# Optimization experiments

Measured on AMD Instinct MI355X. Metric: run time of the kernel, lower is better.

## Reference

```python
"""Two-layer hybrid bidirectional encoder trunk (parallel head groups: differential attention + multi-head latent attention, then SwiGLU FFN), applied with the same weights to two request batches.

Inputs:  x_prompt (BATCH, SEQ, D_MODEL), x_sample (DEC_BATCH, DEC_SEQ, D_MODEL), plus per-layer weights stacked over DEPTH.
Outputs: (y_prompt (BATCH, SEQ, D_MODEL), y_sample (DEC_BATCH, DEC_SEQ, D_MODEL)).
"""
import math
import jax, jax.numpy as jnp
from jax import lax

D_MODEL = 1024
BATCH = 16
SEQ = 2048
DEPTH = 2
DEC_BATCH = 32
DEC_SEQ = 2048

DIFF_HEADS = 4
DIFF_DH = 64
DIFF_DV = 2 * DIFF_DH
DIFF_WIDTH = DIFF_HEADS * DIFF_DV
MLA_HEADS = 4
MLA_NOPE = 128
MLA_ROPE = 64
MLA_V = 128
Q_LORA = 256
KV_LORA = 128
MLA_WIDTH = MLA_HEADS * MLA_V
MIX_WIDTH = DIFF_WIDTH + MLA_WIDTH
IN_COLS = 3 * DIFF_WIDTH + Q_LORA + KV_LORA + MLA_ROPE
D_FF = ((8 * D_MODEL + 3 * 256 - 1) // (3 * 256)) * 256
ROPE_THETA = 10000.0
Q_BLOCK = 128
EPS = 1e-6


def _rms(x, g):
    xf = x.astype(jnp.float32)
    y = xf * lax.rsqrt(jnp.mean(xf * xf, axis=-1, keepdims=True) + EPS)
    return (y * g.astype(jnp.float32)).astype(x.dtype)


def _rope(x, pos):
    d = x.shape[-1]
    half = d // 2
    inv = 1.0 / (ROPE_THETA ** (jnp.arange(half, dtype=jnp.float32) * 2.0 / d))
    ang = pos.astype(jnp.float32)[:, None] * inv[None, :]
    cos = jnp.cos(ang)[None, :, None, :]
    sin = jnp.sin(ang)[None, :, None, :]
    xf = x.astype(jnp.float32)
    x1, x2 = xf[..., :half], xf[..., half:]
    out = jnp.concatenate([x1 * cos - x2 * sin, x2 * cos + x1 * sin], axis=-1)
    return out.astype(x.dtype)


def _to_blocks(t):
    b, s = t.shape[:2]
    return t.reshape((b, s // Q_BLOCK, Q_BLOCK) + t.shape[2:]).swapaxes(0, 1)


def _from_blocks(t):
    nb, b, qb = t.shape[:3]
    return t.swapaxes(0, 1).reshape((b, nb * qb) + t.shape[3:])


def _diff_attention(q, k, v, lam, subln_g, lam_init):
    b, s = q.shape[:2]
    q = q.reshape(b, s, DIFF_HEADS, 2, DIFF_DH)
    k = k.reshape(b, s, DIFF_HEADS, 2, DIFF_DH)
    scale = DIFF_DH ** -0.5

    def blk(qb):
        sc = jnp.einsum('bqhcd,bkhcd->bhcqk', qb, k).astype(jnp.float32) * scale
        p = jax.nn.softmax(sc, axis=-1)
        a = p[:, :, 0] - lam * p[:, :, 1]
        return jnp.einsum('bhqk,bkhe->bqhe', a.astype(v.dtype), v)

    o = _from_blocks(lax.map(blk, _to_blocks(q)))
    o = _rms(o, subln_g) * (1.0 - lam_init)
    return o.reshape(b, s, DIFF_WIDTH)


def _mla_attention(q_nope, q_pe, k_nope, k_pe, v):
    b, s = q_nope.shape[:2]
    scale = (MLA_NOPE + MLA_ROPE) ** -0.5

    def blk(qs):
        qn, qp = qs
        sc = (jnp.einsum('bqhd,bkhd->bhqk', qn, k_nope)
              + jnp.einsum('bqhr,bkr->bhqk', qp, k_pe)).astype(jnp.float32) * scale
        p = jax.nn.softmax(sc, axis=-1)
        return jnp.einsum('bhqk,bkhd->bqhd', p.astype(v.dtype), v)

    o = _from_blocks(lax.map(blk, (_to_blocks(q_nope), _to_blocks(q_pe))))
    return o.reshape(b, s, MLA_WIDTH)


def _layer(x, pos, l, attn_norm, w_in, lam_q1, lam_k1, lam_q2, lam_k2, diff_subln,
           q_a_norm, w_q_b, kv_a_norm, w_kv_b, w_o, ffn_norm, w_gate, w_up, w_down):
    b, s, _ = x.shape
    h = _rms(x, attn_norm[l])
    z = h @ w_in[l]
    o1 = DIFF_WIDTH
    o2 = o1 + DIFF_WIDTH
    o3 = o2 + DIFF_WIDTH
    o4 = o3 + Q_LORA
    o5 = o4 + KV_LORA
    dq = _rope(z[..., :o1].reshape(b, s, 2 * DIFF_HEADS, DIFF_DH), pos)
    dk = _rope(z[..., o1:o2].reshape(b, s, 2 * DIFF_HEADS, DIFF_DH), pos)
    dv = z[..., o2:o3].reshape(b, s, DIFF_HEADS, DIFF_DV)
    c_q = z[..., o3:o4]
    c_kv = z[..., o4:o5]
    k_pe = z[..., o5:]

    lam_init = 0.8 - 0.6 * math.exp(-0.3 * l)
    lam = (jnp.exp(jnp.sum(lam_q1[l].astype(jnp.float32) * lam_k1[l].astype(jnp.float32)))
           - jnp.exp(jnp.sum(lam_q2[l].astype(jnp.float32) * lam_k2[l].astype(jnp.float32)))
           + lam_init)
    y_diff = _diff_attention(dq, dk, dv, lam, diff_subln[l], lam_init)

    qh = (_rms(c_q, q_a_norm[l]) @ w_q_b[l]).reshape(b, s, MLA_HEADS, MLA_NOPE + MLA_ROPE)
    q_nope = qh[..., :MLA_NOPE]
    q_pe = _rope(qh[..., MLA_NOPE:], pos)
    kvh = (_rms(c_kv, kv_a_norm[l]) @ w_kv_b[l]).reshape(b, s, MLA_HEADS, MLA_NOPE + MLA_V)
    k_nope = kvh[..., :MLA_NOPE]
    v = kvh[..., MLA_NOPE:]
    k_pe = _rope(k_pe[:, :, None, :], pos)[:, :, 0, :]
    y_mla = _mla_attention(q_nope, q_pe, k_nope, k_pe, v)

    x = x + jnp.concatenate([y_diff, y_mla], axis=-1) @ w_o[l]

    h = _rms(x, ffn_norm[l])
    x = x + (jax.nn.silu(h @ w_gate[l]) * (h @ w_up[l])) @ w_down[l]
    return x


def _trunk(x, attn_norm, w_in, lam_q1, lam_k1, lam_q2, lam_k2, diff_subln,
           q_a_norm, w_q_b, kv_a_norm, w_kv_b, w_o, ffn_norm, w_gate, w_up, w_down, final_norm):
    pos = jnp.arange(x.shape[1], dtype=jnp.int32)
    for l in range(DEPTH):
        x = _layer(x, pos, l, attn_norm, w_in, lam_q1, lam_k1, lam_q2, lam_k2, diff_subln,
                   q_a_norm, w_q_b, kv_a_norm, w_kv_b, w_o, ffn_norm, w_gate, w_up, w_down)
    return _rms(x, final_norm)


def setup_inputs(seed: int = 0) -> dict:
    key = jax.random.key(seed)
    ks = jax.random.split(key, 20)
    f32 = jnp.float32

    def w(k, shape, fan_in):
        return jax.random.normal(k, shape, f32) * (fan_in ** -0.5)

    def gain(k, shape):
        return 1.0 + 0.05 * jax.random.normal(k, shape, f32)

    return {
        "x_prompt": jax.random.normal(ks[0], (BATCH, SEQ, D_MODEL), f32),
        "x_sample": jax.random.normal(ks[1], (DEC_BATCH, DEC_SEQ, D_MODEL), f32),
        "attn_norm": gain(ks[2], (DEPTH, D_MODEL)),
        "w_in": w(ks[3], (DEPTH, D_MODEL, IN_COLS), D_MODEL),
        "lam_q1": 0.1 * jax.random.normal(ks[4], (DEPTH, DIFF_DH), f32),
        "lam_k1": 0.1 * jax.random.normal(ks[5], (DEPTH, DIFF_DH), f32),
        "lam_q2": 0.1 * jax.random.normal(ks[6], (DEPTH, DIFF_DH), f32),
        "lam_k2": 0.1 * jax.random.normal(ks[7], (DEPTH, DIFF_DH), f32),
        "diff_subln": gain(ks[8], (DEPTH, DIFF_DV)),
        "q_a_norm": gain(ks[9], (DEPTH, Q_LORA)),
        "w_q_b": w(ks[10], (DEPTH, Q_LORA, MLA_HEADS * (MLA_NOPE + MLA_ROPE)), Q_LORA),
        "kv_a_norm": gain(ks[11], (DEPTH, KV_LORA)),
        "w_kv_b": w(ks[12], (DEPTH, KV_LORA, MLA_HEADS * (MLA_NOPE + MLA_V)), KV_LORA),
        "w_o": w(ks[13], (DEPTH, MIX_WIDTH, D_MODEL), MIX_WIDTH),
        "ffn_norm": gain(ks[14], (DEPTH, D_MODEL)),
        "w_gate": w(ks[15], (DEPTH, D_MODEL, D_FF), D_MODEL),
        "w_up": w(ks[16], (DEPTH, D_MODEL, D_FF), D_MODEL),
        "w_down": w(ks[17], (DEPTH, D_FF, D_MODEL), D_FF),
        "final_norm": gain(ks[18], (D_MODEL,)),
    }


def reference(x_prompt, x_sample, attn_norm, w_in, lam_q1, lam_k1, lam_q2, lam_k2, diff_subln,
              q_a_norm, w_q_b, kv_a_norm, w_kv_b, w_o, ffn_norm, w_gate, w_up, w_down, final_norm):
    y_prompt = _trunk(x_prompt, attn_norm, w_in, lam_q1, lam_k1, lam_q2, lam_k2, diff_subln,
                      q_a_norm, w_q_b, kv_a_norm, w_kv_b, w_o, ffn_norm, w_gate, w_up, w_down, final_norm)
    y_sample = _trunk(x_sample, attn_norm, w_in, lam_q1, lam_k1, lam_q2, lam_k2, diff_subln,
                      q_a_norm, w_q_b, kv_a_norm, w_kv_b, w_o, ffn_norm, w_gate, w_up, w_down, final_norm)
    return (y_prompt, y_sample)
```

## Files before the change

kernel.hip:

```cpp
#include <hip/hip_runtime.h>
#include <hip/hip_cooperative_groups.h>
#include <cstdio>
#include <cstdint>
namespace cg = cooperative_groups;
#ifndef PG8_SP2
#define PG8_SP2 true
#endif
#ifndef PG8_ALIGN
#define PG8_ALIGN true
#endif
__device__ __forceinline__ int ltid() { int t = threadIdx.x; asm volatile("" : "+v"(t)); return t; }
namespace pg8 {
#define PG8_LAS __attribute__((address_space(3)))
typedef unsigned short bf16_t;
typedef short bf16x8 __attribute__((ext_vector_type(8)));
typedef float f32x4 __attribute__((ext_vector_type(4)));
typedef unsigned u32x4 __attribute__((ext_vector_type(4)));
constexpr int BM = 256, BK = 64, HALF = 128, HTB = HALF * BK * 2  , STAGE_BYTES = 8 * HTB, NXCD = 8, WGM = 8;

__host__ __device__ __forceinline__ int lds_byte(int r, int c) { const int st = (r >> 4) * 2 + (c >> 5), rr = r & 15, cc = c & 31, ob = rr * 64 + cc * 2; return st * 1024 + (ob ^ (((ob >> 9) & 1) << 5)); }
__host__ __device__ __forceinline__ void stage_rc(int b, int& R, int& C) { const int st = b / 1024, sb = b % 1024, swz = sb ^ (((sb >> 9) & 1) << 5); R = (st >> 1) * 16 + swz / 64; C = (st & 1) * 32 + (swz % 64) / 2; }
__host__ __device__ __forceinline__ int perm32(int rho) { const int n = rho >> 4, i = rho & 15; return 8 * (i >> 2) + 4 * n + (i & 3); }

struct Unit { int pm, pn; };
// ... 440 lines not shown
    SWAIT(); SWRITE(1); __syncthreads();
#pragma unroll 1
    for (int j = 1; j + 1 < NT; j += 2) {
        SBAR(); do { if constexpr (VAR != 3) qkt<DQK>(pB0, pB1, K_lds + SHM_K, qr, r32, hi, -m_reg); else { pB0 = f32x16{}; pB1 = f32x16{}; } } while (0);
        do { if constexpr (VAR != 1) finishSM(pA0, pA1, alA, l_reg, pa0, pa1, pa2, pa3); else finishLite(pA0, pA1, pa0, pa1, pa2, pa3); } while (0); SBAR();
        SLOAD(TK(j + 1)); SBAR();
        do { if constexpr (VAR != 2) pv_d0(o, vb0, pa0, pa1, pa2, pa3); } while (0); do { if constexpr (VAR != 1) partialSM(pB0, pB1, m_reg, mnB, alB, false); else { mnB = m_reg; alB = 1.f; } } while (0);
        __syncthreads(); SWAIT(); SWRITE(0);
        RESC(alB); __syncthreads();
        SBAR(); do { if constexpr (VAR != 3) qkt<DQK>(pA0, pA1, K_lds, qr, r32, hi, -m_reg); else { pA0 = f32x16{}; pA1 = f32x16{}; } } while (0);
        do { if constexpr (VAR != 1) finishSM(pB0, pB1, alB, l_reg, pa0, pa1, pa2, pa3); else finishLite(pB0, pB1, pa0, pa1, pa2, pa3); } while (0); SBAR();
        SLOAD(TK(j + 2)); SBAR();
        do { if constexpr (VAR != 2) pv_d0(o, vb0 + SHM_V, pa0, pa1, pa2, pa3); } while (0); do { if constexpr (VAR != 1) partialSM(pA0, pA1, m_reg, mnA, alA, false); else { mnA = m_reg; alA = 1.f; } } while (0);
        __syncthreads(); SWAIT(); SWRITE(1);
        RESC(alA); __syncthreads();
    }
    SBAR(); do { if constexpr (VAR != 3) qkt<DQK>(pB0, pB1, K_lds + SHM_K, qr, r32, hi, -m_reg); else { pB0 = f32x16{}; pB1 = f32x16{}; } } while (0);
    do { if constexpr (VAR != 1) finishSM(pA0, pA1, alA, l_reg, pa0, pa1, pa2, pa3); else finishLite(pA0, pA1, pa0, pa1, pa2, pa3); } while (0); SBAR();
    do { if constexpr (VAR != 2) pv_d0(o, vb0, pa0, pa1, pa2, pa3); } while (0); do { if constexpr (VAR != 1) partialSM(pB0, pB1, m_reg, mnB, alB, false); else { mnB = m_reg; alB = 1.f; } } while (0);
    __syncthreads(); RESC(alB);
    do { if constexpr (VAR != 1) finishSM(pB0, pB1, alB, l_reg, pa0, pa1, pa2, pa3); else finishLite(pB0, pB1, pa0, pa1, pa2, pa3); } while (0); SBAR();
    do { if constexpr (VAR != 2) pv_d0(o, vb0 + SHM_V, pa0, pa1, pa2, pa3); } while (0);
    if (hi == 0) li_l[r32] = l_reg; asm volatile("s_waitcnt lgkmcnt(0)" ::: "memory");
#pragma unroll
    for (int r = 0; r < 16; ++r) rli[r] = __builtin_amdgcn_rcpf(li_l[crow(r, hi)]);
#undef SLOAD
#undef SWRITE
#undef SWAIT
#undef RESC
}

template <int DQK, int ldq, int ldk, int ldv, int VAR, bool MQA>
__device__ __forceinline__ void attn_core1(const bf16_t* __restrict__ Qb, const bf16_t* __restrict__ Kh,
                                           const bf16_t* __restrict__ Vh, char* lds, f32x16 (&o)[4], float (&rli)[16], int rot) {
    constexpr int ND = DQK / 16, KROWB = DQK * 2, SHM_K = 64 * KROWB, NKC = DQK / 64, CPR = DQK / 8;
    const int tid = ltid(), wid = tid >> 6, lane = tid & 63, r32 = lane & 31, hi = lane >> 5;
    char* V_lds = lds + LDS_V; char* K_lds = lds + LDS_K;
    float* ws = (float*)(lds + LDS_WS) + wid * 64; float* li_l = ws; float* al_l = ws + 32;
    float m_reg = 0.f, l_reg = 0;
#pragma unroll
    for (int d = 0; d < 4; ++d) o[d] = f32x16{};
    bf16x8 qr[ND];
    const bf16_t* Qw = MQA ? Qb + (size_t)((wid & 1) * 32 + r32) * ldq + (wid >> 1) * DQK + hi * 8 : Qb + (size_t)(wid * 32 + r32) * ldq + hi * 8;
#pragma unroll
    for (int d0 = 0; d0 < ND; ++d0) qr[d0] = *reinterpret_cast<const bf16x8*>(Qw + d0 * 16);
    const int sr = tid >> 4, sc = (tid & 15) * 8, vst0 = v_st(sr, sc), vst1 = v_st(32 + sr, sc);
    int kg_off[NKC], kl_off[NKC];
#pragma unroll
    for (int i = 0; i < NKC; ++i) { const int cid = tid + 512 * i, kr = cid / CPR, kc = cid % CPR; kg_off[i] = kr * ldk + kc * 8; kl_off[i] = kr * KROWB + ((kc * 16) ^ (((kr >> 1) & 7) << 4)); }
    const int vb0 = (int)(uintptr_t)V_lds + v_rd_base(lane);
    bf16x8 vs0, vs1, ks[NKC];
#define SLOAD(k0) do { if constexpr (VAR == 4) break; vs0 = *reinterpret_cast<const bf16x8*>(&Vh[(size_t)((k0) + sr) * ldv + sc]); vs1 = *reinterpret_cast<const bf16x8*>(&Vh[(size_t)((k0) + 32 + sr) * ldv + sc]); \
    _Pragma("unroll") for (int i_ = 0; i_ < NKC; ++i_) ks[i_] = *reinterpret_cast<const bf16x8*>(&Kh[(size_t)(k0) * ldk + kg_off[i_]]); } while (0)
#define SWRITE(b) do { if constexpr (VAR == 4) break; *(bf16x8*)(V_lds + (b) * SHM_V + vst0) = vs0; *(bf16x8*)(V_lds + (b) * SHM_V + vst1) = vs1; \
    _Pragma("unroll") for (int i_ = 0; i_ < NKC; ++i_) *(bf16x8*)(K_lds + (b) * SHM_K + kl_off[i_]) = ks[i_]; } while (0)
#define SWAIT() asm volatile("s_waitcnt vmcnt(0)" ::: "memory")
#define RESC(a) do { if (__any((a) < 1.f)) { if (hi == 0) al_l[r32] = (a); asm volatile("s_waitcnt lgkmcnt(0)" ::: "memory"); \
    _Pragma("unroll") for (int d = 0; d < 4; ++d) _Pragma("unroll") for (int r = 0; r < 16; ++r) o[d][r] *= al_l[crow(r, hi)]; } } while (0)
    f32x16 p0, p1; float mn, al; bf16x8 pa0, pa1, pa2, pa3; constexpr int NT = SEQ / KVBLK;
    __syncthreads();
    SLOAD(TK(0)); SWAIT(); SWRITE(0); SLOAD(TK(1)); __syncthreads();
#pragma unroll 1
    for (int j = 0; j < NT; ++j) {
        const int cur = j & 1;
        SBAR(); do { if constexpr (VAR != 3) qkt<DQK>(p0, p1, K_lds + cur * SHM_K, qr, r32, hi, -m_reg); else { p0 = f32x16{}; p1 = f32x16{}; } } while (0);
        if (j + 1 < NT) { SWAIT(); SWRITE(cur ^ 1); }
        if (j + 2 < NT) SLOAD(TK(j + 2));
        SBAR();
        do { if constexpr (VAR != 1) partialSM(p0, p1, m_reg, mn, al, j == 0); else { mn = m_reg; al = 1.f; } } while (0); RESC(al);
        do { if constexpr (VAR != 1) finishSM(p0, p1, al, l_reg, pa0, pa1, pa2, pa3); else finishLite(p0, p1, pa0, pa1, pa2, pa3); } while (0); SBAR();
        do { if constexpr (VAR != 2) pv_d0(o, vb0 + cur * SHM_V, pa0, pa1, pa2, pa3); } while (0);
        __syncthreads();
    }
    if (hi == 0) li_l[r32] = l_reg; asm volatile("s_waitcnt lgkmcnt(0)" ::: "memory");
#pragma unroll
    for (int r = 0; r < 16; ++r) rli[r] = __builtin_amdgcn_rcpf(li_l[crow(r, hi)]);
#undef SLOAD
#undef SWRITE
#undef SWAIT
#undef RESC
}


template <int DQK, int ldq, int ldk, int ldv, int VAR, bool MQA>
__device__ __forceinline__ void attn_core1d(const bf16_t* __restrict__ Qb, const bf16_t* __restrict__ Kh,
                                            const bf16_t* __restrict__ Vh, char* lds, f32x16 (&o)[4], float (&rli)[16], int rot) {
    constexpr int ND = DQK / 16, KROWB = DQK * 2, SHM_K = 64 * KROWB, NKP = SHM_K / 8192;
    const int tid = ltid(), wid = tid >> 6, lane = tid & 63, r32 = lane & 31, hi = lane >> 5;
    const int widu = __builtin_amdgcn_readfirstlane(wid);
    char* V_lds = lds + LDS_V; char* K_lds = lds + LDS_K;
    float* ws = (float*)(lds + LDS_WS) + wid * 64; float* li_l = ws; float* al_l = ws + 32;
    float m_reg = 0.f, l_reg = 0;
#pragma unroll
    for (int d = 0; d < 4; ++d) o[d] = f32x16{};
    bf16x8 qr[ND];
    const bf16_t* Qw = MQA ? Qb + (size_t)((wid & 1) * 32 + r32) * ldq + (wid >> 1) * DQK + hi * 8 : Qb + (size_t)(wid * 32 + r32) * ldq + hi * 8;
#pragma unroll
    for (int d0 = 0; d0 < ND; ++d0) qr[d0] = *reinterpret_cast<const bf16x8*>(Qw + d0 * 16);
    int kgo[NKP], vgo[2];
#pragma unroll
    for (int i = 0; i < NKP; ++i) { const int b = (widu + 8 * i) * 1024 + 16 * lane, kr = b / KROWB, cs = (b % KROWB) >> 4, c = (cs & ~7) | ((cs & 7) ^ ((kr >> 1) & 7)); kgo[i] = kr * ldk + c * 8; }
#pragma unroll
    for (int i = 0; i < 2; ++i) { const int b = (widu + 8 * i) * 1024 + 16 * lane, st = b >> 9, w2 = (b & 511) >> 1, kk = (st >> 2) * 8 + (w2 >> 5), k = (kk & ~0xC) | ((kk & 4) << 1) | ((kk & 8) >> 1), c = (st & 3) * 32 + (w2 & 31); vgo[i] = k * ldv + c; }
    const int vb0 = (int)(uintptr_t)V_lds + v_rd_base(lane);
    PG8_LAS unsigned char* lds3 = (PG8_LAS unsigned char*)lds;
#define DMA(k0, buf) do { if constexpr (VAR == 4) break; \
    _Pragma("unroll") for (int i_ = 0; i_ < NKP; ++i_) __builtin_amdgcn_global_load_lds((const unsigned*)(Kh + (size_t)(k0) * ldk + kgo[i_]), (PG8_LAS unsigned*)(lds3 + LDS_K + (buf) * SHM_K + (widu + 8 * i_) * 1024), 16, 0, 0); \
    _Pragma("unroll") for (int i_ = 0; i_ < 2; ++i_) __builtin_amdgcn_global_load_lds((const unsigned*)(Vh + (size_t)(k0) * ldv + vgo[i_]), (PG8_LAS unsigned*)(lds3 + LDS_V + (buf) * SHM_V + (widu + 8 * i_) * 1024), 16, 0, 0); } while (0)
#define RESC(a) do { if (__any((a) < 1.f)) { if (hi == 0) al_l[r32] = (a); asm volatile("s_waitcnt lgkmcnt(0)" ::: "memory"); \
    _Pragma("unroll") for (int d = 0; d < 4; ++d) _Pragma("unroll") for (int r = 0; r < 16; ++r) o[d][r] *= al_l[crow(r, hi)]; } } while (0)
    f32x16 p0, p1; float mn, al; bf16x8 pa0, pa1, pa2, pa3; constexpr int NT = SEQ / KVBLK;
    __syncthreads();
    DMA(TK(0), 0); asm volatile("s_waitcnt vmcnt(0)" ::: "memory"); __syncthreads();
#pragma unroll 1
    for (int j = 0; j < NT; ++j) {
        const int cur = j & 1;
        if (j + 1 < NT) DMA(TK(j + 1), cur ^ 1);
        SBAR(); do { if constexpr (VAR != 3) qkt<DQK>(p0, p1, K_lds + cur * SHM_K, qr, r32, hi, -m_reg); else { p0 = f32x16{}; p1 = f32x16{}; } } while (0);
        do { if constexpr (VAR != 1) partialSM(p0, p1, m_reg, mn, al, j == 0); else { mn = m_reg; al = 1.f; } } while (0); RESC(al);
        do { if constexpr (VAR != 1) finishSM(p0, p1, al, l_reg, pa0, pa1, pa2, pa3); else finishLite(p0, p1, pa0, pa1, pa2, pa3); } while (0); SBAR();
        do { if constexpr (VAR != 2) pv_d0(o, vb0 + cur * SHM_V, pa0, pa1, pa2, pa3); } while (0);
        asm volatile("s_waitcnt vmcnt(0)" ::: "memory");
        __syncthreads();
    }
    if (hi == 0) li_l[r32] = l_reg; asm volatile("s_waitcnt lgkmcnt(0)" ::: "memory");
#pragma unroll
    for (int r = 0; r < 16; ++r) rli[r] = __builtin_amdgcn_rcpf(li_l[crow(r, hi)]);
#undef DMA
#undef RESC
}
__device__ __forceinline__ bf16_t f2bf(float x) { return (bf16_t)(cvtpk(x, x) & 0xffffu); }
}

struct AttnPtrs { const bf16_t *Qd, *Kd, *Vd, *Qm, *Km, *Vm; bf16_t* AO; float* stash; const float* subln; float lam_init; };

template <int VAR> __device__ __forceinline__ void mla_unit(const AttnPtrs& P, int seq, int qb64, char* lds) {
    const int tid = ltid(), wid = tid >> 6, lane = tid & 63, r32 = lane & 31, hi = lane >> 5;
    const size_t rowq = (size_t)seq * SEQ + qb64 * 64, rowk = (size_t)seq * SEQ;
    att::f32x16 o[4]; float rli[16];
    att::attn_core1d<192, 768, 192, 192, VAR, true>(P.Qm + rowq * 768, P.Km + rowk * 192, P.Km + rowk * 192, lds, o, rli, (qb64 & 7) * 4);
    bf16_t* Ow = P.AO + (rowq + (wid & 1) * 32 + 4 * hi) * 1024 + 512 + (wid >> 1) * 128 + r32;
#pragma unroll
    for (int r = 0; r < 16; ++r) { bf16_t* pr = Ow + ((r & 3) + 8 * (r >> 2)) * 1024; asm volatile("" : "+v"(pr));
#pragma unroll
        for (int d0 = 0; d0 < 4; ++d0) pr[d0 * 32] = att::f2bf(o[d0][r] * rli[r]); }
}

template <int VAR> __device__ __forceinline__ void diff_unit(const AttnPtrs& P, int seq, int h, int qb, float lam, char* lds) {
    const int tid = ltid(), wid = tid >> 6, lane = tid & 63, r32 = lane & 31, hi = lane >> 5;
    const size_t rowq = (size_t)seq * SEQ + qb * 256, rowk = (size_t)seq * SEQ;
    float* st = P.stash + (size_t)blockIdx.x * 32768 + tid * 64;
    att::f32x16 o[4]; float rli[16];
    att::attn_core1d<64, 512, 512, 512, VAR, false>(P.Qd + rowq * 512 + (2 * h) * 64, P.Kd + rowk * 512 + (2 * h) * 64, P.Vd + rowk * 512 + h * 128, lds, o, rli, qb * 4);
#pragma unroll
    for (int d0 = 0; d0 < 4; ++d0)
#pragma unroll
        for (int r = 0; r < 16; r += 4) *(f32x4*)(st + d0 * 16 + r) = (f32x4){o[d0][r] * rli[r], o[d0][r + 1] * rli[r + 1], o[d0][r + 2] * rli[r + 2], o[d0][r + 3] * rli[r + 3]};
    att::attn_core1d<64, 512, 512, 512, VAR, false>(P.Qd + rowq * 512 + (2 * h + 1) * 64, P.Kd + rowk * 512 + (2 * h + 1) * 64, P.Vd + rowk * 512 + h * 128, lds, o, rli, qb * 4);
    float g[4];
#pragma unroll
    for (int d0 = 0; d0 < 4; ++d0) g[d0] = P.subln[d0 * 32 + r32] * (1.0f - P.lam_init);
    bf16_t* Ow = P.AO + (rowq + wid * 32 + 4 * hi) * 1024 + h * 128 + r32;
#pragma unroll
    for (int r = 0; r < 16; ++r) {
        float y[4], s = 0.f;
#pragma unroll
        for (int d0 = 0; d0 < 4; ++d0) { y[d0] = st[d0 * 16 + r] - lam * (o[d0][r] * rli[r]); s += y[d0] * y[d0]; }
        s += __shfl_xor(s, 1); s += __shfl_xor(s, 2); s += __shfl_xor(s, 4); s += __shfl_xor(s, 8); s += __shfl_xor(s, 16);
        const float rn = __builtin_amdgcn_rsqf(s * (1.0f / 128.0f) + EPS);
        bf16_t* pr = Ow + ((r & 3) + 8 * (r >> 2)) * 1024; asm volatile("" : "+v"(pr));
#pragma unroll
        for (int d0 = 0; d0 < 4; ++d0) pr[d0 * 32] = att::f2bf(y[d0] * rn * g[d0]);
    }
}

enum { W_IN = 0, W_Q, W_KV, W_O, W_GU, W_D };
__device__ __forceinline__ int map_in(int p) {
    const int pn = p >> 8, bj = (p >> 7) & 1, wc = (p >> 5) & 3, i = p & 31;
    if (pn < 4) return pn * 256 + wc * 64 + bj * 32 + i;
    if (pn < 7) return p;
    if (bj == 0) return wc < 3 ? 1792 + wc * 32 + i : 1920 + i;
    return wc == 0 ? 1888 + i : (wc == 3 ? 1952 + i : -1);
}
__device__ __forceinline__ int map_q(int p) {
    const int pn = p >> 8, bj = (p >> 7) & 1, wc = (p >> 5) & 3, i = p & 31;
    if (pn < 2) return (2 * pn + bj) * 192 + wc * 32 + i;
    return wc * 192 + 128 + bj * 32 + i;
}
__device__ __forceinline__ void prep_item(const float* W, const float* W2, const float* gain, int K, int ldw, int which, bf16_t* dst, int item, int nkb, float* tile) {
    const int tid = ltid(), pb = item / nkb, kb = item % nkb, p0 = pb * 64, k0 = kb * 64;
    const int pp = tid & 63, p = p0 + pp; int lc = p; const float* src = W;
    if (which == W_IN) lc = map_in(p);
    else if (which == W_Q) lc = map_q(p);
    else if (which == W_GU) { lc = (p >> 8) * 128 + (p & 127); if ((p >> 7) & 1) src = W2; }
#pragma unroll
    for (int i = 0; i < 8; ++i) { const int kk = (tid >> 6) + 8 * i; float v = 0.f;
        if (lc >= 0) { v = src[(size_t)(k0 + kk) * ldw + lc]; if (gain) v *= gain[k0 + kk]; }
        tile[kk * 65 + pp] = v; }
    __syncthreads();
    const int pr = tid >> 3, kc = (tid & 7) * 8; const float* s = tile + kc * 65 + pr;
    u32x4 o; o.x = cvt_pk_bf16(s[0], s[65]); o.y = cvt_pk_bf16(s[130], s[195]); o.z = cvt_pk_bf16(s[260], s[325]); o.w = cvt_pk_bf16(s[390], s[455]);
    *(u32x4*)(dst + (size_t)(p0 + pr) * K + k0 + kc) = o;
    __syncthreads();
}

__device__ __forceinline__ void prep_qkv_item(const float* Wq, const float* gq, const float* Wkv, const float* gkv, bf16_t* dst, int item, float* tile) {
    const int tid = ltid(), pb = item / 6, kb = item % 6, p0 = pb * 64, k0 = kb * 64;
    const int pp = tid & 63, p = p0 + pp;
    const bool isq = p0 < 768; const bool live = isq ? (kb < 4) : (kb >= 4);
    const float* src = isq ? Wq : Wkv; const float* gain = isq ? gq : gkv; const int ldw = isq ? 768 : 1024, kof = isq ? 0 : 256, lc = isq ? map_q(p) : p - 768;
#pragma unroll
    for (int i = 0; i < 8; ++i) { const int kk = (tid >> 6) + 8 * i; float v = 0.f;
        if (live) v = src[(size_t)(k0 + kk - kof) * ldw + lc] * gain[k0 + kk - kof];
        tile[kk * 65 + pp] = v; }
    __syncthreads();
    const int pr = tid >> 3, kc = (tid & 7) * 8; const float* t = tile + kc * 65 + pr;
    u32x4 o; o.x = cvt_pk_bf16(t[0], t[65]); o.y = cvt_pk_bf16(t[130], t[195]); o.z = cvt_pk_bf16(t[260], t[325]); o.w = cvt_pk_bf16(t[390], t[455]);
    *(u32x4*)(dst + (size_t)(p0 + pr) * 384 + k0 + kc) = o;
    __syncthreads();
}

__device__ __forceinline__ void absorb_qk(const float* Wqb_all, const float* gq_all, const float* Wkvb_all, const float* gkv_all, unsigned char* ws, int t) {
    const int kb = t & 31, j = (t >> 5) & 127, h = (t >> 12) & 3, l = t >> 14;
    const float* Wqb = Wqb_all + (size_t)l * 256 * 768 + (size_t)(8 * kb) * 768 + 192 * h;
    const float* Wk = Wkvb_all + (size_t)l * 128 * 1024 + (size_t)j * 1024 + 256 * h;
    float acc[8];
#pragma unroll
    for (int kk = 0; kk < 8; ++kk) acc[kk] = 0.f;
#pragma unroll 1
    for (int i = 0; i < 128; i += 4) {
        const f32x4 b = ld4g(Wk + i);
#pragma unroll
        for (int kk = 0; kk < 8; ++kk) { const f32x4 a = ld4g(Wqb + (size_t)kk * 768 + i); acc[kk] += (a[0] * b[0] + a[1] * b[1]) + (a[2] * b[2] + a[3] * b[3]); }
    }
    const float gk = gkv_all[l * 128 + j]; const float* gq = gq_all + l * 256 + 8 * kb;
    bf16_t* dst = (bf16_t*)(ws + WS_W + l * W_LAYER + OW_Q) + (size_t)((h >> 1) * 256 + (h & 1) * 128 + j) * 256 + 8 * kb;
    u32x4 o; o.x = cvt_pk_bf16(acc[0] * gk * gq[0], acc[1] * gk * gq[1]); o.y = cvt_pk_bf16(acc[2] * gk * gq[2], acc[3] * gk * gq[3]);
    o.z = cvt_pk_bf16(acc[4] * gk * gq[4], acc[5] * gk * gq[5]); o.w = cvt_pk_bf16(acc[6] * gk * gq[6], acc[7] * gk * gq[7]);
    *(GAS u32x4*)dst = o;
}
__device__ __forceinline__ void absorb_vo(const float* Wkvb_all, const float* gkv_all, const float* Wo_all, unsigned char* ws, int t) {
    const int n = t & 1023, jb = (t >> 10) & 15, h = (t >> 14) & 3, l = t >> 16;
    const float* Wv = Wkvb_all + (size_t)l * 128 * 1024 + (size_t)(8 * jb) * 1024 + 256 * h + 128;
    const float* Wo = Wo_all + (size_t)l * DM * DM + (size_t)(512 + 128 * h) * DM + n;
    float acc[8];
#pragma unroll
    for (int jj = 0; jj < 8; ++jj) acc[jj] = 0.f;
#pragma unroll 1
    for (int i = 0; i < 128; i += 4) {
        const float b0 = ld1g(Wo + (size_t)i * DM), b1 = ld1g(Wo + (size_t)(i + 1) * DM), b2 = ld1g(Wo + (size_t)(i + 2) * DM), b3 = ld1g(Wo + (size_t)(i + 3) * DM);
#pragma unroll
        for (int jj = 0; jj < 8; ++jj) { const f32x4 a = ld4g(Wv + (size_t)jj * 1024 + i); acc[jj] += (a[0] * b0 + a[1] * b1) + (a[2] * b2 + a[3] * b3); }
    }
    const float* gk = gkv_all + l * 128 + 8 * jb;
    bf16_t* dst = (bf16_t*)(ws + WS_W + l * W_LAYER + OW_O) + (size_t)n * DM + 512 + 128 * h + 8 * jb;
    u32x4 o; o.x = cvt_pk_bf16(acc[0] * gk[0], acc[1] * gk[1]); o.y = cvt_pk_bf16(acc[2] * gk[2], acc[3] * gk[3]);
    o.z = cvt_pk_bf16(acc[4] * gk[4], acc[5] * gk[5]); o.w = cvt_pk_bf16(acc[6] * gk[6], acc[7] * gk[7]);
    *(GAS u32x4*)dst = o;
}
__device__ __forceinline__ float wave_sum(float v) {
#pragma unroll
    for (int o = 1; o < 64; o <<= 1) v += __shfl_xor(v, o);
    return v;
}


#define LAS __attribute__((address_space(3)))
#define XB_TMO      128
#define XB_XCNT(j)  (256  + 64 * (j))
#define XB_XSUB(j)  (1280 + 64 * (j))
#define XB_XGEN(j)  (2304 + 64 * (j))
#define XB_TOP      3328
#define XB_TOPGEN   3392
#define XCD_BAR_WORDS 3456
#define XB_SPIN_CAP (1u << 18)

__device__ __forceinline__ unsigned xb_ld(unsigned* p)              { return __hip_atomic_load(p, __ATOMIC_RELAXED, __HIP_MEMORY_SCOPE_AGENT); }
__device__ __forceinline__ unsigned xb_add(unsigned* p, unsigned v) { return __hip_atomic_fetch_add(p, v, __ATOMIC_RELAXED, __HIP_MEMORY_SCOPE_AGENT); }
__device__ __forceinline__ unsigned xb_xcc_id() { return (unsigned)__builtin_amdgcn_s_getreg((3 << 11) | 20) & 0xFu; }
#define XB_SPIN(cond, bar) do { unsigned _sp = 0; while (cond) { __builtin_amdgcn_s_sleep(1); \
    if ((++_sp & 255u) == 0u) { if (xb_ld(&(bar)[XB_TMO])) break; if (_sp > XB_SPIN_CAP) { atomicAdd(&(bar)[XB_TMO], 1u); break; } } } } while (0)

struct XcdBarrier {
    unsigned* bar; unsigned x;
    volatile LAS unsigned* st;
};

__device__ __forceinline__ XcdBarrier xcd_barrier_post(unsigned* bar, volatile LAS unsigned* st) {
    XcdBarrier b; b.bar = bar; b.x = xb_xcc_id(); b.st = st;
    if (ltid() == 0) (void)xb_add(&bar[XB_XCNT(b.x)], 1u);
    return b;
}
__device__ __forceinline__ void xcd_barrier_complete(unsigned* bar, unsigned x, unsigned& nloc, unsigned& nx) {
    const unsigned G = gridDim.x * gridDim.y * gridDim.z;
    unsigned sum, cnt, mine, sp = 0u;
    for (;;) {
        sum = 0u; cnt = 0u; mine = 0u;
#pragma unroll
        for (unsigned j = 0; j < 16; ++j) { const unsigned c = xb_ld(&bar[XB_XCNT(j)]); sum += c; cnt += (c > 0u) ? 1u : 0u; mine = (j == x) ? c : mine; }
        if (sum == G) break;
        __builtin_amdgcn_s_sleep(1);
        if ((++sp & 255u) == 0u) { if (xb_ld(&bar[XB_TMO])) break; if (sp > XB_SPIN_CAP) { atomicAdd(&bar[XB_TMO], 1u); break; } }
    }
    nloc = mine > 0u ? mine : 1u; nx = cnt > 0u ? cnt : 1u;
}

__device__ __forceinline__ void xcd_barrier(const XcdBarrier& b) {
    asm volatile("s_waitcnt vmcnt(0)" ::: "memory");
    __syncthreads();
    if (ltid() == 0) {
        unsigned* bar = b.bar;
        __builtin_amdgcn_s_waitcnt(0);
        unsigned nloc = b.st[0], nx = b.st[1];
        if (nloc == 0u) { xcd_barrier_complete(bar, b.x, nloc, nx); b.st[0] = nloc; b.st[1] = nx; }
        const unsigned old = xb_add(&bar[XB_XSUB(b.x)], 1u);
        const unsigned gen = old / nloc;
        if (old + 1u == (gen + 1u) * nloc) {
            __builtin_amdgcn_fence(__ATOMIC_RELEASE, "agent");
            asm volatile("s_waitcnt vmcnt(0)" ::: "memory");
            const unsigned og = xb_add(&bar[XB_TOP], 1u);
            const unsigned tg = og / nx;
            if (og + 1u == (tg + 1u) * nx) xb_add(&bar[XB_TOPGEN], 1u);
            else XB_SPIN(xb_ld(&bar[XB_TOPGEN]) == tg, bar);
            __builtin_amdgcn_fence(__ATOMIC_ACQUIRE, "agent");
            xb_add(&bar[XB_XGEN(b.x)], 1u);
            asm volatile("s_waitcnt vmcnt(0)" ::: "memory");
        } else {
            XB_SPIN(xb_ld(&bar[XB_XGEN(b.x)]) == gen, bar);
            __builtin_amdgcn_fence(__ATOMIC_ACQUIRE, "agent");
            asm volatile("s_waitcnt vmcnt(0)" ::: "memory");
        }
    }
    __syncthreads();
}
struct Args { const float* in[19]; float* out; unsigned char* ws; int ph_lo, ph_hi; };
constexpr int PPL = (REPK == -2) ? 6 : 7, PPC = 2 + DEPTH * PPL, NPHASE = 1 + NCH * PPC;

__global__ void __launch_bounds__(NTHR, 2) fwd_kernel(Args args) {
    extern __shared__ __attribute__((aligned(16))) unsigned char lds[];
    PG8_LAS unsigned char* lds3 = (PG8_LAS unsigned char*)lds;
    const int G = gridDim.x, bx = blockIdx.x;
    const int vcu = (G % 8 == 0) ? (bx % 8) * (G / 8) + bx / 8 : bx;
    volatile LAS unsigned* bst = (volatile LAS unsigned*)(lds3 + 131072 + 1024);
    { const int t0 = ltid(); if (t0 < 2) bst[t0] = 0u; }
    __syncthreads();
    (void)xcd_barrier_post((unsigned*)(args.ws + WS_BAR), bst);
    for (int ph = args.ph_lo; ph < args.ph_hi; ++ph) {
    unsigned char* ws = args.ws; asm volatile("" : "+s"(ws));
    const float* rope = (const float*)(ws + WS_ROPE);
    u64* ssq_all = (u64*)(ws + WS_SSQ);
    unsigned char* dob = (unsigned char*)args.out; asm volatile("" : "+s"(dob));
    bf16_t* XB = (bf16_t*)(ws + WS_XB); bf16_t* AO = (bf16_t*)(dob + DO_AO);
    bf16_t* Qd = (bf16_t*)(dob + DO_QD); bf16_t* Kd = (bf16_t*)(dob + DO_KD); bf16_t* Vd = (bf16_t*)(ws + WS_VD);
    bf16_t* CQ = (bf16_t*)(ws + WS_CQ); bf16_t* CKV = nullptr;
    bf16_t* Qm = (bf16_t*)(ws + WS_QM); bf16_t* Km = (bf16_t*)(ws + WS_KM); bf16_t* Vm = (bf16_t*)(ws + WS_VM);
    bf16_t* ACT = (bf16_t*)(ws + WS_ACT);
    {
        if (ph == 0 && (PHMASK & 1)) {
            float* tile = (float*)lds;
            constexpr int nIn = 32 * 16, nQR = 16, nO = 16 * 8, nGU = 88 * 16, nD = 16 * 44, nL = nIn + nQR + nO + nGU + nD;
#pragma unroll 1
            for (int it = bx; it < DEPTH * nL; it += G) {
                const int l = it / nL; int r = it % nL; unsigned char* wl = ws + WS_W + l * W_LAYER;
                if (r < nIn) { prep_item(args.in[3] + (size_t)l * DM * IN_COLS, nullptr, args.in[2] + l * DM, DM, IN_COLS, W_IN, (bf16_t*)(wl + OW_IN), r, 16, tile); continue; } r -= nIn;
                if (r < nQR) { prep_item(args.in[10] + (size_t)l * 256 * 768, nullptr, args.in[9] + l * 256, 256, 768, W_Q, (bf16_t*)(wl + OW_Q), 32 + r, 4, tile); continue; } r -= nQR;
                if (r < nO) { prep_item(args.in[13] + (size_t)l * DM * DM, nullptr, nullptr, DM, DM, W_O, (bf16_t*)(wl + OW_O), (r >> 3) * 16 + (r & 7), 16, tile); continue; } r -= nO;
                if (r < nGU) { prep_item(args.in[15] + (size_t)l * DM * DFF, args.in[16] + (size_t)l * DM * DFF, args.in[14] + l * DM, DM, DFF, W_GU, (bf16_t*)(wl + OW_GU), r, 16, tile); continue; } r -= nGU;
                prep_item(args.in[17] + (size_t)l * DFF * DM, nullptr, nullptr, DFF, DM, W_D, (bf16_t*)(wl + OW_D), r, 44, tile);
            }
#pragma unroll 1
            for (int t = bx * NTHR + ltid(); t < DEPTH * 16384; t += G * NTHR) { asm volatile("" : "+v"(t)); absorb_qk(args.in[10], args.in[9], args.in[12], args.in[11], ws, t); }
#pragma unroll 1
            for (int t = bx * NTHR + ltid(); t < DEPTH * 65536; t += G * NTHR) { asm volatile("" : "+v"(t)); absorb_vo(args.in[12], args.in[11], args.in[13], ws, t); }
#pragma unroll 1
            for (int e = bx * NTHR + ltid(); e < SEQ * 32; e += G * NTHR) { asm volatile("" : "+v"(e));
                const int pos = e >> 5, i = e & 31;
                const float inv = __builtin_amdgcn_exp2f(-(float)i * (13.287712379549449f / 32.0f));
                float t = ((float)pos * inv) * 0.15915494309189535f; t -= floorf(t);
                float* rt = (float*)(ws + WS_ROPE);
                rt[pos * 64 + i] = __builtin_amdgcn_cosf(t); rt[pos * 64 + 32 + i] = __builtin_amdgcn_sinf(t);
            }
#pragma unroll 1
            for (int e = bx * NTHR + ltid(); e < 8 * MTOT; e += G * NTHR) { asm volatile("" : "+v"(e)); ssq_all[MTOT + e] = 0ull; }
        } else {
            const int c = (ph - 1) / PPC, q = (ph - 1) % PPC;
            const int rows = MTOT, rbase = 0, nseq = rows / SEQ; (void)c;
            const float* xin0 = args.in[0]; const float* xin1 = args.in[1] - (size_t)ROWS0 * DM;
            float* outc = args.out + (size_t)rbase * DM;
            if (q == PPC - 1) {
                const int tq = ltid(), lane = tq & 63, wave = __builtin_amdgcn_readfirstlane(tq >> 6);
                const float* gf = args.in[18];
                f32x4 gg[4];
#pragma unroll
                for (int j = 0; j < 4; ++j) gg[j] = ld4g(gf + 4 * lane + 256 * j);
                const u64* ssqf = ssq_all + (size_t)8 * MTOT + rbase;
                const int NGW = G * NWAVES;
                int row = vcu * NWAVES + wave;
#pragma unroll 1
                for (; row < rows; row += 4 * NGW) {
                    unsigned long long v[4][4]; float rs[4];
#pragma unroll
                    for (int b = 0; b < 4; ++b) { const int rr = (row + b * NGW < rows) ? row + b * NGW : row;
                        rs[b] = __builtin_amdgcn_rsqf(ldssq(ssqf + rr) * (1.0f / 1024.0f) + EPS);
                        const GAS unsigned long long* xr = (const GAS unsigned long long*)(XB + (size_t)rr * DM) + lane;
#pragma unroll
                        for (int j = 0; j < 4; ++j) v[b][j] = xr[64 * j]; }
#pragma unroll
                    for (int b = 0; b < 4; ++b) { const int rr = row + b * NGW; if (rr < rows) {
                        float* orow = outc + (size_t)rr * DM + 4 * lane;
#pragma unroll
                        for (int j = 0; j < 4; ++j) { const unsigned lo = (unsigned)v[b][j], hi = (unsigned)(v[b][j] >> 32);
                            const f32x4 x = {__uint_as_float(lo << 16), __uint_as_float(lo & 0xffff0000u), __uint_as_float(hi << 16), __uint_as_float(hi & 0xffff0000u)};
                            st4g(orow + 256 * j, x * rs[b] * gg[j]); } } }
                }
            } else if (q == 0 && (PHMASK & 4)) {
                const int tq = ltid(), lane = tq & 63, wave = __builtin_amdgcn_readfirstlane(tq >> 6);
                u64* ssq0 = ssq_all + rbase;
                const int NGW = G * NWAVES;
                int row = vcu * NWAVES + wave;
#pragma unroll 1
                for (; row + 3 * NGW < rows; row += 4 * NGW) {
                    f32x4 v[4][4];
#pragma unroll
                    for (int b = 0; b < 4; ++b) { const int rq = row + b * NGW; const f32x4* xr = (const f32x4*)((rq < ROWS0 ? xin0 : xin1) + (size_t)rq * DM) + lane;
#pragma unroll
                        for (int j = 0; j < 4; ++j) v[b][j] = xr[64 * j]; }
#pragma unroll
                    for (int b = 0; b < 4; ++b) { const int rr = row + b * NGW;
                        float sm = 0.f; unsigned long long* o8 = (unsigned long long*)(XB + (size_t)rr * DM) + lane;
#pragma unroll
                        for (int j = 0; j < 4; ++j) { const f32x4 w = v[b][j]; sm += (w[0] * w[0] + w[1] * w[1]) + (w[2] * w[2] + w[3] * w[3]);
                            o8[64 * j] = (unsigned long long)cvt_pk_bf16(w[0], w[1]) | ((unsigned long long)cvt_pk_bf16(w[2], w[3]) << 32); }
                        sm = wave_sum(sm);
                        if (lane == 0) ssq0[rr] = (u64)(sm * SSQ_FX); }
                }
#pragma unroll 1
                for (; row < rows; row += NGW) {
                    const f32x4* xr = (const f32x4*)((row < ROWS0 ? xin0 : xin1) + (size_t)row * DM) + lane; float sm = 0.f;
                    unsigned long long* o8 = (unsigned long long*)(XB + (size_t)row * DM) + lane;
#pragma unroll
                    for (int j = 0; j < 4; ++j) { const f32x4 w = xr[64 * j]; sm += (w[0] * w[0] + w[1] * w[1]) + (w[2] * w[2] + w[3] * w[3]);
                        o8[64 * j] = (unsigned long long)cvt_pk_bf16(w[0], w[1]) | ((unsigned long long)cvt_pk_bf16(w[2], w[3]) << 32); }
                    sm = wave_sum(sm);
                    if (lane == 0) ssq0[row] = (u64)(sm * SSQ_FX);
                }
            } else {
                const int l = (q - 1) / PPL, k0 = (q - 1) % PPL, k = (k0 < 6) ? k0 : REPK;
                unsigned char* wl = ws + WS_W + l * W_LAYER;
                const u64* ssq_in = (l == 0) ? ssq_all + rbase : ssq_all + (size_t)(1 + 3) * MTOT + rbase;
                u64* ssq_q = ssq_all + (size_t)(1 + 4 * l + 0) * MTOT + rbase;
                u64* ssq_kv = ssq_all + (size_t)(1 + 4 * l + 1) * MTOT + rbase;
                u64* ssq_ffn = ssq_all + (size_t)(1 + 4 * l + 2) * MTOT + rbase;
                u64* ssq_x = ssq_all + (size_t)(1 + 4 * l + 3) * MTOT + rbase;
                if (k == 0 && (PHMASK & 8)) {
// ... 83 lines not shown
```

Baseline: 8.159 ms.

## Software-pipeline QK^T LDS reads in 1D attention and unroll weight-absorb loops

Replaces the QK^T routine in the 1D attention core with a hand-scheduled version that issues ds_read_b128 two k-steps ahead, waiting on lgkmcnt before each pair of MFMAs, to overlap LDS latency with matrix math. It also raises the unroll factor of the absorb_qk/absorb_vo inner loops so more global loads are in flight. The absorb_qk loop is restricted to the first 128 threads per block, changing how that prep work is spread across threads. The inline-asm waitcnt scheme relies on a fixed count of outstanding LDS ops, so it is fragile if the compiler reorders or adds other LDS accesses.

```diff
diff --git a/kernel.hip b/kernel.hip
--- a/kernel.hip
+++ b/kernel.hip
@@ -546,6 +546,42 @@
 }
 
 
+template <int OFF> __device__ __forceinline__ u32x4 k_read(int addr) {
+    u32x4 r; asm volatile("ds_read_b128 %0, %1 offset:%2" : "=&v"(r) : "v"(addr), "i"(OFF) : "memory"); return r;
+}
+template <int DQK, int D0> __device__ __forceinline__ void qk_issue(const int (&ad)[4], u32x4& y0, u32x4& y1) {
+    constexpr int A = (D0 >> 2) * 128, B = D0 & 3;
+    y0 = k_read<A>(ad[B]); y1 = k_read<A + 32 * DQK * 2>(ad[B]);
+}
+template <int DQK, int D0> __device__ __forceinline__ void qk_step(f32x16& p0, f32x16& p1, const int (&ad)[4], const bf16x8* qr, u32x4& c0, u32x4& c1) {
+    constexpr int ND = DQK / 16;
+    if constexpr (D0 < ND) {
+        if constexpr (D0 + 1 < ND) asm volatile("s_waitcnt lgkmcnt(2)" ::: "memory"); else asm volatile("s_waitcnt lgkmcnt(0)" ::: "memory");
+        SBAR();
+        p0 = __builtin_amdgcn_mfma_f32_32x32x16_bf16(__builtin_bit_cast(bf16x8, c0), qr[D0], p0, 0, 0, 0);
+        p1 = __builtin_amdgcn_mfma_f32_32x32x16_bf16(__builtin_bit_cast(bf16x8, c1), qr[D0], p1, 0, 0, 0);
+        if constexpr (D0 + 2 < ND) qk_issue<DQK, D0 + 2>(ad, c0, c1);
+    }
+}
+template <int DQK>
+__device__ __forceinline__ void qkt_p(f32x16& p0, f32x16& p1, int kbase, const bf16x8* qr, int r32, int hi, float negm) {
+    static_assert(DQK / 16 <= 12 && DQK / 16 >= 2, "k-steps");
+#pragma unroll
+    for (int r = 0; r < 16; ++r) { p0[r] = negm; p1[r] = negm; }
+    const int sw = ((r32 >> 1) & 7) << 4, rowb = kbase + r32 * (DQK * 2);
+    int ad[4];
+#pragma unroll
+    for (int b = 0; b < 4; ++b) ad[b] = rowb + ((b * 32 + hi * 16) ^ sw);
+    u32x4 xa0, xa1, xb0, xb1;
+    qk_issue<DQK, 0>(ad, xa0, xa1); qk_issue<DQK, 1>(ad, xb0, xb1);
+    qk_step<DQK, 0>(p0, p1, ad, qr, xa0, xa1); qk_step<DQK, 1>(p0, p1, ad, qr, xb0, xb1);
+    qk_step<DQK, 2>(p0, p1, ad, qr, xa0, xa1); qk_step<DQK, 3>(p0, p1, ad, qr, xb0, xb1);
+    qk_step<DQK, 4>(p0, p1, ad, qr, xa0, xa1); qk_step<DQK, 5>(p0, p1, ad, qr, xb0, xb1);
+    qk_step<DQK, 6>(p0, p1, ad, qr, xa0, xa1); qk_step<DQK, 7>(p0, p1, ad, qr, xb0, xb1);
+    qk_step<DQK, 8>(p0, p1, ad, qr, xa0, xa1); qk_step<DQK, 9>(p0, p1, ad, qr, xb0, xb1);
+    qk_step<DQK, 10>(p0, p1, ad, qr, xa0, xa1); qk_step<DQK, 11>(p0, p1, ad, qr, xb0, xb1);
+}
+
 template <int DQK, int ldq, int ldk, int ldv, int VAR, bool MQA>
 __device__ __forceinline__ void attn_core1d(const bf16_t* __restrict__ Qb, const bf16_t* __restrict__ Kh,
                                             const bf16_t* __restrict__ Vh, char* lds, f32x16 (&o)[4], float (&rli)[16], int rot) {
@@ -566,7 +602,7 @@
     for (int i = 0; i < NKP; ++i) { const int b = (widu + 8 * i) * 1024 + 16 * lane, kr = b / KROWB, cs = (b % KROWB) >> 4, c = (cs & ~7) | ((cs & 7) ^ ((kr >> 1) & 7)); kgo[i] = kr * ldk + c * 8; }
 #pragma unroll
     for (int i = 0; i < 2; ++i) { const int b = (widu + 8 * i) * 1024 + 16 * lane, st = b >> 9, w2 = (b & 511) >> 1, kk = (st >> 2) * 8 + (w2 >> 5), k = (kk & ~0xC) | ((kk & 4) << 1) | ((kk & 8) >> 1), c = (st & 3) * 32 + (w2 & 31); vgo[i] = k * ldv + c; }
-    const int vb0 = (int)(uintptr_t)V_lds + v_rd_base(lane);
+    const int vb0 = (int)(uintptr_t)V_lds + v_rd_base(lane), kb0 = (int)(uintptr_t)K_lds;
     PG8_LAS unsigned char* lds3 = (PG8_LAS unsigned char*)lds;
 #define DMA(k0, buf) do { if constexpr (VAR == 4) break; \
     _Pragma("unroll") for (int i_ = 0; i_ < NKP; ++i_) __builtin_amdgcn_global_load_lds((const unsigned*)(Kh + (size_t)(k0) * ldk + kgo[i_]), (PG8_LAS unsigned*)(lds3 + LDS_K + (buf) * SHM_K + (widu + 8 * i_) * 1024), 16, 0, 0); \
@@ -580,7 +616,7 @@
     for (int j = 0; j < NT; ++j) {
         const int cur = j & 1;
         if (j + 1 < NT) DMA(TK(j + 1), cur ^ 1);
-        SBAR(); do { if constexpr (VAR != 3) qkt<DQK>(p0, p1, K_lds + cur * SHM_K, qr, r32, hi, -m_reg); else { p0 = f32x16{}; p1 = f32x16{}; } } while (0);
+        SBAR(); do { if constexpr (VAR != 3) qkt_p<DQK>(p0, p1, kb0 + cur * SHM_K, qr, r32, hi, -m_reg); else { p0 = f32x16{}; p1 = f32x16{}; } } while (0);
         do { if constexpr (VAR != 1) partialSM(p0, p1, m_reg, mn, al, j == 0); else { mn = m_reg; al = 1.f; } } while (0); RESC(al);
         do { if constexpr (VAR != 1) finishSM(p0, p1, al, l_reg, pa0, pa1, pa2, pa3); else finishLite(p0, p1, pa0, pa1, pa2, pa3); } while (0); SBAR();
         do { if constexpr (VAR != 2) pv_d0(o, vb0 + cur * SHM_V, pa0, pa1, pa2, pa3); } while (0);
@@ -691,7 +727,7 @@
     float acc[8];
 #pragma unroll
     for (int kk = 0; kk < 8; ++kk) acc[kk] = 0.f;
-#pragma unroll 1
+#pragma unroll 4
     for (int i = 0; i < 128; i += 4) {
         const f32x4 b = ld4g(Wk + i);
 #pragma unroll
@@ -710,7 +746,7 @@
     float acc[8];
 #pragma unroll
     for (int jj = 0; jj < 8; ++jj) acc[jj] = 0.f;
-#pragma unroll 1
+#pragma unroll 4
     for (int i = 0; i < 128; i += 4) {
         const float b0 = ld1g(Wo + (size_t)i * DM), b1 = ld1g(Wo + (size_t)(i + 1) * DM), b2 = ld1g(Wo + (size_t)(i + 2) * DM), b3 = ld1g(Wo + (size_t)(i + 3) * DM);
 #pragma unroll
@@ -833,7 +869,7 @@
                 prep_item(args.in[17] + (size_t)l * DFF * DM, nullptr, nullptr, DFF, DM, W_D, (bf16_t*)(wl + OW_D), r, 44, tile);
             }
 #pragma unroll 1
-            for (int t = bx * NTHR + ltid(); t < DEPTH * 16384; t += G * NTHR) { asm volatile("" : "+v"(t)); absorb_qk(args.in[10], args.in[9], args.in[12], args.in[11], ws, t); }
+            for (int t = bx * 128 + ltid(); t < DEPTH * 16384 && ltid() < 128; t += G * 128) { asm volatile("" : "+v"(t)); absorb_qk(args.in[10], args.in[9], args.in[12], args.in[11], ws, t); }
 #pragma unroll 1
             for (int t = bx * NTHR + ltid(); t < DEPTH * 65536; t += G * NTHR) { asm volatile("" : "+v"(t)); absorb_vo(args.in[12], args.in[11], args.in[13], ws, t); }
 #pragma unroll 1
```

After: 8.062 ms. Within noise of the previous version (-1.2%).
